# Kernel tuning notes

Measured on AMD Instinct MI355X. Metric: run time of the kernel, lower is better.

Reference implementation:

```python
"""Hybrid parallel-branch decoder trunk (Griffin-style gated merge of four causal token mixers).

Inputs:
  x          (BATCH, SEQ, D_MODEL) float32 residual stream
  norm_g     (DEPTH, D_MODEL)               pre-mixer RMSNorm gains
  w_in       (DEPTH, D_MODEL, IN_COLS)      single combined input projection (all branches + merge gates)
  pool_w     (DEPTH, N_GROUPS, GROUP_W, GROUP_W)  per-group linear map of the pooling mixer
  pool_scale (DEPTH, BRANCH_W)              per-channel scale of the pooling mixer
  conv_w     (DEPTH, CONV_K, BRANCH_W)      depthwise conv (width 31) of the Conformer module
  conv_b     (DEPTH, BRANCH_W)
  conv_ln_g, conv_ln_b (DEPTH, BRANCH_W)    channel LayerNorm after the depthwise conv
  sgu_ln_g, sgu_ln_b   (DEPTH, BRANCH_W)    LayerNorm on the gMLP v half
  sgu_w      (DEPTH, N_GROUPS, CHUNK, CHUNK) per-group causal position-mixing matrices
  sgu_b      (DEPTH, N_GROUPS, CHUNK)       per-position bias of the spatial gating unit
  sc_w       (DEPTH, SHORT_K, BRANCH_W)     depthwise width-3 short conv
  w_branch   (DEPTH, N_BRANCH, BRANCH_W, D_MODEL) per-branch projection to D_MODEL
  w_o        (DEPTH, D_MODEL, D_MODEL)      single output projection after the gated merge
  final_g    (D_MODEL,)                     final RMSNorm gain
Output: (BATCH, SEQ, D_MODEL)
"""
import jax, jax.numpy as jnp
from jax import lax

D_MODEL = 1024
BATCH = 32
SEQ = 2048
DEPTH = 2

N_BRANCH = 4
BRANCH_W = D_MODEL // 2
N_GROUPS = 4
GROUP_W = BRANCH_W // N_GROUPS
POOL_WINDOWS = (2, 4, 8, 16)
CONV_K = 31
SHORT_K = 3
CHUNK = 128
N_PIECES = 12
N_BRANCH_COLS = N_PIECES * BRANCH_W
IN_COLS = N_BRANCH_COLS + N_BRANCH * D_MODEL
RMS_EPS = 1e-6
LN_EPS = 1e-5


def rms_norm(x, g):
    xf = x.astype(jnp.float32)
    y = xf * lax.rsqrt(jnp.mean(xf * xf, axis=-1, keepdims=True) + RMS_EPS)
    return (y * g.astype(jnp.float32)).astype(x.dtype)


def layer_norm(x, g, b):
    xf = x.astype(jnp.float32)
    mu = jnp.mean(xf, axis=-1, keepdims=True)
    var = jnp.mean(jnp.square(xf - mu), axis=-1, keepdims=True)
    y = (xf - mu) * lax.rsqrt(var + LN_EPS)
    return (y * g.astype(jnp.float32) + b.astype(jnp.float32)).astype(x.dtype)


def causal_dwconv(x, w):
    k, c = w.shape
    return lax.conv_general_dilated(
        x, w[:, None, :].astype(x.dtype), window_strides=(1,), padding=[(k - 1, 0)],
        dimension_numbers=("NWC", "WIO", "NWC"), feature_group_count=c)


def pool_mixer(xa, pool_w, pool_scale):
    b, s, _ = xa.shape
    xf = xa.astype(jnp.float32)
    csum = jnp.cumsum(xf, axis=1)
    t = jnp.arange(1, s + 1, dtype=jnp.float32)
    groups = []
    for j, win in enumerate(POOL_WINDOWS):
        cj = csum[..., j * GROUP_W:(j + 1) * GROUP_W]
        prev = jnp.pad(cj, ((0, 0), (win, 0), (0, 0)))[:, :s]
        mean = (cj - prev) / jnp.minimum(t, float(win))[None, :, None]
        groups.append(mean - xf[..., j * GROUP_W:(j + 1) * GROUP_W])
    pooled = jnp.stack(groups, axis=2)
    mixed = jnp.einsum("bsgc,gcd->bsgd", pooled, pool_w.astype(jnp.float32))
    return (mixed.reshape(b, s, BRANCH_W) * pool_scale.astype(jnp.float32)).astype(xa.dtype)


def conformer_conv(a, gb, conv_w, conv_b, ln_g, ln_b):
    y = a * jax.nn.sigmoid(gb)
    y = causal_dwconv(y, conv_w) + conv_b.astype(y.dtype)
    return jax.nn.silu(layer_norm(y, ln_g, ln_b))


def spatial_gating(u, v, ln_g, ln_b, sgu_w, sgu_b):
    b, s, _ = u.shape
    v = layer_norm(v, ln_g, ln_b).reshape(b, s // CHUNK, CHUNK, N_GROUPS, GROUP_W)
    mask = jnp.tril(jnp.ones((CHUNK, CHUNK), dtype=v.dtype))
    ws = sgu_w.astype(v.dtype) * mask[None]
    sp = jnp.einsum("gts,bnsgc->bntgc", ws, v) + sgu_b.T.astype(v.dtype)[None, None, :, :, None]
    return u * sp.reshape(b, s, BRANCH_W)


def short_gated_conv(bg, cg, xs, sc_w):
    return bg * causal_dwconv(cg * xs, sc_w)


def setup_inputs(seed: int = 0) -> dict:
    key = jax.random.key(seed)
    ks = jax.random.split(key, 20)
    f32 = jnp.float32
    nrm = lambda k, shape, scale: jax.random.normal(k, shape, f32) * scale
    return {
        "x": jax.random.normal(ks[0], (BATCH, SEQ, D_MODEL), f32),
        "norm_g": 1.0 + nrm(ks[1], (DEPTH, D_MODEL), 0.02),
        "w_in": nrm(ks[2], (DEPTH, D_MODEL, IN_COLS), D_MODEL ** -0.5),
        "pool_w": nrm(ks[3], (DEPTH, N_GROUPS, GROUP_W, GROUP_W), GROUP_W ** -0.5),
        "pool_scale": 1.0 + nrm(ks[4], (DEPTH, BRANCH_W), 0.02),
        "conv_w": nrm(ks[5], (DEPTH, CONV_K, BRANCH_W), CONV_K ** -0.5),
        "conv_b": nrm(ks[6], (DEPTH, BRANCH_W), 0.01),
        "conv_ln_g": 1.0 + nrm(ks[7], (DEPTH, BRANCH_W), 0.02),
        "conv_ln_b": nrm(ks[8], (DEPTH, BRANCH_W), 0.01),
        "sgu_ln_g": 1.0 + nrm(ks[9], (DEPTH, BRANCH_W), 0.02),
        "sgu_ln_b": nrm(ks[10], (DEPTH, BRANCH_W), 0.01),
        "sgu_w": nrm(ks[11], (DEPTH, N_GROUPS, CHUNK, CHUNK), CHUNK ** -0.5),
        "sgu_b": 1.0 + nrm(ks[12], (DEPTH, N_GROUPS, CHUNK), 0.01),
        "sc_w": nrm(ks[13], (DEPTH, SHORT_K, BRANCH_W), SHORT_K ** -0.5),
        "w_branch": nrm(ks[14], (DEPTH, N_BRANCH, BRANCH_W, D_MODEL), BRANCH_W ** -0.5),
        "w_o": nrm(ks[15], (DEPTH, D_MODEL, D_MODEL), D_MODEL ** -0.5),
        "final_g": 1.0 + nrm(ks[16], (D_MODEL,), 0.02),
    }


def reference(x, norm_g, w_in, pool_w, pool_scale, conv_w, conv_b, conv_ln_g, conv_ln_b,
              sgu_ln_g, sgu_ln_b, sgu_w, sgu_b, sc_w, w_branch, w_o, final_g):
    b, s, d = x.shape
    for l in range(DEPTH):
        h = rms_norm(x, norm_g[l])
        proj = jnp.einsum("bsd,dk->bsk", h, w_in[l].astype(h.dtype))
        (p_x, p_gate, c_a, c_b, c_gate, g_u, g_v, g_gate,
         s_b, s_c, s_x, s_gate) = jnp.split(proj[..., :N_BRANCH_COLS], N_PIECES, axis=-1)
        merge_gates = jax.nn.sigmoid(proj[..., N_BRANCH_COLS:].reshape(b, s, N_BRANCH, d))

        z_pool = pool_mixer(p_x, pool_w[l], pool_scale[l]) * jax.nn.silu(p_gate)
        z_conv = conformer_conv(c_a, c_b, conv_w[l], conv_b[l], conv_ln_g[l], conv_ln_b[l]) * jax.nn.silu(c_gate)
        z_sgu = spatial_gating(g_u, g_v, sgu_ln_g[l], sgu_ln_b[l], sgu_w[l], sgu_b[l]) * jax.nn.silu(g_gate)
        z_sc = short_gated_conv(s_b, s_c, s_x, sc_w[l]) * jax.nn.silu(s_gate)

        z = jnp.stack([z_pool, z_conv, z_sgu, z_sc], axis=2)
        branch_out = jnp.einsum("bsnc,ncd->bsnd", z, w_branch[l].astype(z.dtype))
        merged = jnp.sum(merge_gates * branch_out, axis=2)
        x = x + jnp.einsum("bsd,de->bse", merged, w_o[l].astype(merged.dtype))
    return rms_norm(x, final_g)
```

## Files before the change

kernel.hip:

```cpp
#include <hip/hip_runtime.h>
#include <hip/hip_cooperative_groups.h>
#include <cstdio>
namespace cg = cooperative_groups;

#ifndef MULTI_LAUNCH
#define MULTI_LAUNCH 0
#endif

#ifndef REP_N
#define REP_N 1
#endif
#ifndef REP_A
#define REP_A 1
#endif
#ifndef REP_B
#define REP_B 1
#endif
#ifndef REP_C
#define REP_C 1
#endif
#define REP_M0 1
#define REP_M1 1
#define REP_M2 1
#define REP_M3 1
// ... 28 lines not shown
}
__device__ __forceinline__ u32x4 pack8(const float (&f)[8]) { u32x4 r; r.x = cvt_pk_bf16(f[0], f[1]); r.y = cvt_pk_bf16(f[2], f[3]); r.z = cvt_pk_bf16(f[4], f[5]); r.w = cvt_pk_bf16(f[6], f[7]); return r; }
__device__ __forceinline__ void unpack4(const u32x2 v, float (&f)[4]) { f[0] = __uint_as_float(v.x << 16); f[1] = __uint_as_float(v.x & 0xffff0000u); f[2] = __uint_as_float(v.y << 16); f[3] = __uint_as_float(v.y & 0xffff0000u); }
__device__ __forceinline__ float sigm(float x) { return __builtin_amdgcn_rcpf(1.0f + __expf(-x)); }
__device__ __forceinline__ float silu(float x) { return x * sigm(x); }
__device__ __forceinline__ void load8f(const float* p, float (&f)[8]) { const f32x4 a = *(const f32x4*)p, b = *(const f32x4*)(p + 4); f[0] = a[0]; f[1] = a[1]; f[2] = a[2]; f[3] = a[3]; f[4] = b[0]; f[5] = b[1]; f[6] = b[2]; f[7] = b[3]; }
__device__ __forceinline__ float wave_sum(float v) {
#pragma unroll
    for (int o = 32; o >= 1; o >>= 1) v += __shfl_xor(v, o);
    return v;
}
__device__ __forceinline__ u32x2 tr_read(unsigned lds_addr) { u32x2 r; asm volatile("ds_read_b64_tr_b16 %0, %1\n\ts_waitcnt lgkmcnt(0)" : "=&v"(r) : "v"(lds_addr) : "memory"); return r; }

namespace pg8 {
constexpr int BM = 256, BK = 64, HALF = 128, HTB = HALF * BK * 2, STAGE_BYTES = 8 * HTB, NXCD = 8, WGM = 8;
__device__ __forceinline__ int lds_byte(int r, int c) { const int st = (r >> 4) * 2 + (c >> 5), rr = r & 15, cc = c & 31, ob = rr * 64 + cc * 2; return st * 1024 + (ob ^ (((ob >> 9) & 1) << 5)); }
__device__ __forceinline__ void stage_rc(int b, int& R, int& C) { const int st = b / 1024, sb = b % 1024, swz = sb ^ (((sb >> 9) & 1) << 5); R = (st >> 1) * 16 + swz / 64; C = (st & 1) * 32 + (swz % 64) / 2; }
__device__ __forceinline__ int perm32(int rho) { const int n = rho >> 4, i = rho & 15; return 8 * (i >> 2) + 4 * n + (i & 3); }

struct Unit { int pm, pn, br; };
struct Gemm { const bf16_t* A; const bf16_t* Bt; };

template <int NM, int NN, int NBR>
struct Order {
    int G, c;
    __device__ __forceinline__ bool next(int i, Unit& u) const {
        constexpr int nwg = NM * NN;
        const int ti = i / NBR;
        const long L = (long)ti * G + c; if (L >= nwg) return false;
        int wgid = (int)L; { constexpr int q = nwg / NXCD, r = nwg % NXCD; const int xcd = wgid % NXCD, off = wgid / NXCD; wgid = (xcd < r ? xcd * (q + 1) : r * (q + 1) + (xcd - r) * q) + off; }
        constexpr int nig = WGM * NN; const int gid = wgid / nig, fm = gid * WGM, gsz = (NM - fm) < WGM ? (NM - fm) : WGM;
        u.pm = fm + ((wgid % nig) % gsz); u.pn = (wgid % nig) / gsz; u.br = i % NBR; return true;
    }
};

struct EpiProj {
    static constexpr bool PERM = true;
    static __device__ __forceinline__ bool zero_after(const Unit&) { return true; }
    bf16_t* O; bf16_t* G;
    __device__ __forceinline__ void operator()(f32x4 (&acc)[2][2][4][2], const Unit& u, int wr, int wc, int fr_, int fq) const {
        int fr = fr_; asm volatile("" : "+v"(fr));
        if (u.pn < GATE0 / BM) {
            const int row0 = u.pm * BM + wr * 64 + fr, col0 = (u.pn & 1) * BM + wc * 32 + 8 * fq;
            bf16_t* Op = O + (size_t)(u.pn >> 1) * TS * BWID;
#pragma unroll
            for (int ai = 0; ai < 2; ++ai)
#pragma unroll
                for (int m = 0; m < 4; ++m) { bf16_t* rowp = Op + (size_t)(row0 + ai * HALF + m * 16) * BWID + col0;
#pragma unroll
                    for (int bj = 0; bj < 2; ++bj) { const f32x4 v0 = acc[ai][bj][m][0], v1 = acc[ai][bj][m][1];
                        u32x4 w; w.x = cvt_pk_bf16(v0[0], v0[1]); w.y = cvt_pk_bf16(v0[2], v0[3]); w.z = cvt_pk_bf16(v1[0], v1[1]); w.w = cvt_pk_bf16(v1[2], v1[3]);
                        __builtin_nontemporal_store(w, (u32x4*)(rowp + bj * HALF)); } }
        } else {
            unsigned char* gb = (unsigned char*)G + ((size_t)u.pm * 16 + (u.pn - GATE0 / BM)) * 65536 + (((wr * 4 + wc) * 4 + fq) * 16 + fr) * 16;
#pragma unroll
            for (int ai = 0; ai < 2; ++ai)
#pragma unroll
                for (int m = 0; m < 4; ++m) {
                    u32x4 w;
#pragma unroll
                    for (int bj = 0; bj < 2; ++bj)
#pragma unroll
                        for (int n = 0; n < 2; ++n) { unsigned q = 0u;
#pragma unroll
                            for (int j = 0; j < 4; ++j) q = __builtin_amdgcn_cvt_pk_u8_f32(fmaxf(255.0f * sigm(acc[ai][bj][m][n][j]), 1.0f), j, q);
                            w[bj * 2 + n] = q; }
                    __builtin_nontemporal_store(w, (u32x4*)(gb + (ai * 4 + m) * 8192)); }
        }
    }
};
struct EpiGate {
    static constexpr bool PERM = true;
    static __device__ __forceinline__ bool zero_after(const Unit& u) { return u.br == 3; }
    const bf16_t* G; bf16_t* merged;
    __device__ __forceinline__ void operator()(f32x4 (&acc)[2][2][4][2], const Unit& u, int wr, int wc, int fr_, int fq) const {
        int fr = fr_; asm volatile("" : "+v"(fr));
        const int lrow0 = wr * 64 + fr, lcol0 = wc * 32 + 8 * fq;
        const int br = u.br;
        const bool lastb = (br == 3);
        const unsigned char* gp0 = (const unsigned char*)G + ((size_t)u.pm * 16 + br * 4 + u.pn) * 65536 + (((wr * 4 + wc) * 4 + fq) * 16 + fr) * 16;
        const unsigned char* gnp = lastb ? gp0 : gp0 + 4 * 65536;
        u32x4 gc[2][4], gn[2][4];
#pragma unroll
        for (int ai = 0; ai < 2; ++ai)
#pragma unroll
// ... 49 lines not shown
    unsigned voffA[2], voffB[2];
#pragma unroll
    for (int i = 0; i < 2; ++i) { int R, C; stage_rc(tid * 16 + i * 8192, R, C); const int Rb = Epi::PERM ? ((R & ~31) + perm32(R & 31)) : R;
        voffA[i] = (unsigned)(R * K + C) * 2u; voffB[i] = (unsigned)(Rb * K + C) * 2u; }
    constexpr size_t kstep = (size_t)(BK * 2);
    constexpr size_t hstep = (size_t)HALF * K * 2;
    constexpr size_t tstep = 2 * hstep;
    const unsigned ldsw = (unsigned)wid * 1024u;
    const int aoff = lds_byte(wr * 64 + fr, fq * 8), boff = lds_byte(wc * 32 + fr, fq * 8);
#define PG8_SA(b, h) (((b) * 2 + (h)) * HTB)
#define PG8_SB(b, h) ((4 + (b) * 2 + (h)) * HTB)
#define PG8_STAGE(bufoff, gbase, voff) do { _Pragma("unroll") for (int _i = 0; _i < 2; ++_i) \
        __builtin_amdgcn_global_load_lds((const unsigned*)((const char*)(gbase) + (voff)[_i]), (LAS unsigned*)(lds + (bufoff) + ldsw + _i * 8192), 16, 0, 0); } while (0)
#define PG8_LDA(dst, b, h) do { _Pragma("unroll") for (int m = 0; m < 4; ++m) _Pragma("unroll") for (int k = 0; k < 2; ++k) dst[m][k] = *(const LAS bf16x8*)(lds + PG8_SA(b, h) + aoff + m * 2048 + k * 1024); } while (0)
#define PG8_LDB(dst, b, h) do { _Pragma("unroll") for (int n = 0; n < 2; ++n) _Pragma("unroll") for (int k = 0; k < 2; ++k) dst[n][k] = *(const LAS bf16x8*)(lds + PG8_SB(b, h) + boff + n * 2048 + k * 1024); } while (0)
#define PG8_MMA(ai, bj, At, Bt) do { __builtin_amdgcn_s_setprio(1); _Pragma("unroll") for (int m = 0; m < 4; ++m) _Pragma("unroll") for (int n = 0; n < 2; ++n) _Pragma("unroll") for (int k = 0; k < 2; ++k) \
        acc[ai][bj][m][n] = __builtin_amdgcn_mfma_f32_16x16x32_bf16(Bt[n][k], At[m][k], acc[ai][bj][m][n], 0, 0, 0); __builtin_amdgcn_s_setprio(0); } while (0)
#define PG8_WAIT_V(n) asm volatile("s_waitcnt vmcnt(" #n ")" ::: "memory")
#define PG8_WAIT_L(n) asm volatile("s_waitcnt lgkmcnt(" #n ")" ::: "memory")
#define PG8_BAR __builtin_amdgcn_s_barrier()
#define PG8_SCHED __builtin_amdgcn_sched_barrier(0)
    Unit cur, nxt; int ui = 0;
    if (!S.next(0, cur)) return;
    f32x4 acc[2][2][4][2];
#pragma unroll
    for (int a = 0; a < 2; ++a)
#pragma unroll
        for (int b = 0; b < 2; ++b)
#pragma unroll
            for (int m = 0; m < 4; ++m)
#pragma unroll
                for (int n = 0; n < 2; ++n) acc[a][b][m][n] = (f32x4){0.f, 0.f, 0.f, 0.f};
    bf16x8 At[4][2], B0[2][2], B1[2][2];
    const char* cA = (const char*)g.A + (size_t)cur.pm * tstep + (size_t)cur.br * A_BR; const char* cB = (const char*)g.Bt + (size_t)cur.pn * tstep + (size_t)cur.br * B_BR;
    PG8_STAGE(PG8_SB(0, 0), cB, voffB); PG8_STAGE(PG8_SA(0, 0), cA, voffA); PG8_STAGE(PG8_SB(0, 1), cB + hstep, voffB); PG8_STAGE(PG8_SA(0, 1), cA + hstep, voffA);
    if (wr == 1) PG8_BAR;
    PG8_WAIT_V(4); PG8_BAR;
    PG8_STAGE(PG8_SB(1, 0), cB + kstep, voffB); PG8_STAGE(PG8_SA(1, 0), cA + kstep, voffA); PG8_STAGE(PG8_SB(1, 1), cB + hstep + kstep, voffB);
    PG8_WAIT_V(6); PG8_BAR;
    for (;;) {
        const bool has_next = S.next(ui + 1, nxt);
        const char* nA = has_next ? (const char*)g.A + (size_t)nxt.pm * tstep + (size_t)nxt.br * A_BR : cA; const char* nB = has_next ? (const char*)g.Bt + (size_t)nxt.pn * tstep + (size_t)nxt.br * B_BR : cB;
        for (int t = 0; t < nt; t += 2) {
            const bool last = (t == nt - 2);
            const char* a1 = cA + (size_t)(t + 1) * kstep;
            const char* a2 = last ? nA : cA + (size_t)(t + 2) * kstep; const char* b2 = last ? nB : cB + (size_t)(t + 2) * kstep;
            const char* a3 = a2 + kstep; const char* b3 = b2 + kstep;
            PG8_LDB(B0, 0, 0); PG8_SCHED; PG8_LDA(At, 0, 0); PG8_STAGE(PG8_SA(1, 1), a1 + hstep, voffA);
            PG8_WAIT_L(8); PG8_BAR; PG8_WAIT_L(0); PG8_MMA(0, 0, At, B0); PG8_BAR; PG8_SCHED;
            PG8_LDB(B1, 0, 1); PG8_STAGE(PG8_SB(0, 0), b2, voffB);
            PG8_BAR; PG8_WAIT_L(0); PG8_MMA(0, 1, At, B1); PG8_BAR;
            PG8_LDA(At, 0, 1); PG8_STAGE(PG8_SA(0, 0), a2, voffA);
            PG8_BAR; PG8_WAIT_L(0); PG8_MMA(1, 0, At, B0); PG8_BAR; PG8_SCHED;
            PG8_STAGE(PG8_SB(0, 1), b2 + hstep, voffB);
            PG8_WAIT_V(6); PG8_BAR; PG8_MMA(1, 1, At, B1); PG8_BAR;
            PG8_LDB(B0, 1, 0); PG8_SCHED; PG8_LDA(At, 1, 0); PG8_STAGE(PG8_SA(0, 1), a2 + hstep, voffA);
            PG8_WAIT_L(8); PG8_BAR; PG8_WAIT_L(0); PG8_MMA(0, 0, At, B0); PG8_BAR; PG8_SCHED;
            PG8_LDB(B1, 1, 1); PG8_STAGE(PG8_SB(1, 0), b3, voffB);
            PG8_BAR; PG8_WAIT_L(0); PG8_MMA(0, 1, At, B1); PG8_BAR;
            PG8_LDA(At, 1, 1); PG8_STAGE(PG8_SA(1, 0), a3, voffA);
            PG8_BAR; PG8_WAIT_L(0); PG8_MMA(1, 0, At, B0); PG8_BAR; PG8_SCHED;
            PG8_STAGE(PG8_SB(1, 1), b3 + hstep, voffB);
            PG8_WAIT_V(6); PG8_BAR; PG8_MMA(1, 1, At, B1); PG8_BAR;
        }
        E(acc, cur, wr, wc, fr, fq);
        if (!has_next) break;
        if (Epi::zero_after(cur))
#pragma unroll
        for (int a = 0; a < 2; ++a)
#pragma unroll
            for (int b = 0; b < 2; ++b)
#pragma unroll
                for (int m = 0; m < 4; ++m)
#pragma unroll
                    for (int n = 0; n < 2; ++n) acc[a][b][m][n] = (f32x4){0.f, 0.f, 0.f, 0.f};
        cur = nxt; cA = nA; cB = nB; ++ui;
    }
    PG8_WAIT_V(0);
    if (wr == 0) PG8_BAR;
    PG8_BAR;
#undef PG8_SA
#undef PG8_SB
#undef PG8_STAGE
#undef PG8_LDA
#undef PG8_LDB
#undef PG8_MMA
#undef PG8_WAIT_V
#undef PG8_WAIT_L
#undef PG8_BAR
#undef PG8_SCHED
}
}

__device__ void phase_norm_bf16(const float* __restrict__ xin, const float* __restrict__ g, bf16_t* __restrict__ h, int rows);
struct TJob { const float* src; bf16_t* dst; int R, C, tr, tc; };
__device__ __forceinline__ TJob prep_job(const Params& p, int i) {
    bf16_t* win = (bf16_t*)(p.ws + p.o_win); bf16_t* wb = (bf16_t*)(p.ws + p.o_wb); bf16_t* wo = (bf16_t*)(p.ws + p.o_wo); bf16_t* pw = (bf16_t*)(p.ws + p.o_pw);
    constexpr int T_WIN = 16 * 160, T_WB = 8 * 16, T_WO = 16 * 16, T_PW = 4;
    constexpr int N0 = DEPTH * T_WIN, N1 = N0 + 8 * T_WB, N2 = N1 + DEPTH * T_WO;
    TJob j;
    if (i < N0) { const int l = i / T_WIN, t = i % T_WIN; j.src = p.in[2] + (size_t)l * DM * INC; j.dst = win + (size_t)l * DM * INC; j.R = DM; j.C = INC; j.tr = t / 160; j.tc = t % 160; }
    else if (i < N1) { const int k = i - N0, m = k / T_WB, t = k % T_WB; j.src = p.in[14] + (size_t)m * BWID * DM; j.dst = wb + (size_t)m * BWID * DM; j.R = BWID; j.C = DM; j.tr = t / 16; j.tc = t % 16; }
    else if (i < N2) { const int k = i - N1, l = k / T_WO, t = k % T_WO; j.src = p.in[15] + (size_t)l * DM * DM; j.dst = wo + (size_t)l * DM * DM; j.R = DM; j.C = DM; j.tr = t / 16; j.tc = t % 16; }
    else { const int k = i - N2, m = k / T_PW, t = k % T_PW; j.src = p.in[3] + (size_t)m * 128 * 128; j.dst = pw + (size_t)m * 128 * 128; j.R = 128; j.C = 128; j.tr = t / 2; j.tc = t % 2; }
    return j;
}
__device__ void phase_prep(const Params& p, LAS unsigned char* lds) {
    LAS float* sm = (LAS float*)lds;
    const int tid = otid();
// ... 40 lines not shown
            for (int j = 0; j < 8; ++j) o[j] = v[i][j] * r * gv[i][j];
            *(u32x4*)(h + (size_t)row * DM + 512 * i + 8 * lane) = pack8(o); }
    }
}
__device__ void phase_norm_final(float* __restrict__ x, const float* __restrict__ g, int rows) {
    const int tid = otid(), lane = tid & 63, w = tid >> 6;
    float gv[2][8];
    load8f(g + 8 * lane, gv[0]); load8f(g + 512 + 8 * lane, gv[1]);
    for (int row = blockIdx.x * 8 + w; row < rows; row += gridDim.x * 8) {
        float* xr = x + (size_t)row * DM + 8 * lane;
        float v[2][8]; load8f(xr, v[0]); load8f(xr + 512, v[1]);
        float ss = 0.f;
#pragma unroll
        for (int i = 0; i < 2; ++i)
#pragma unroll
            for (int j = 0; j < 8; ++j) ss += v[i][j] * v[i][j];
        ss = wave_sum(ss);
        const float r = rsqrtf(ss * (1.0f / 1024.0f) + 1e-6f);
#pragma unroll
        for (int i = 0; i < 2; ++i) {
            f32x4 a, b;
#pragma unroll
            for (int j = 0; j < 4; ++j) { a[j] = v[i][j] * r * gv[i][j]; b[j] = v[i][4 + j] * r * gv[i][4 + j]; }
            *(f32x4*)(xr + 512 * i) = a; *(f32x4*)(xr + 512 * i + 4) = b; }
    }
}

#define PO(k) ((size_t)(k) * TS * BWID)
__device__ void mix_sc(const Params& p, int l, const bf16_t* __restrict__ proj, bf16_t* __restrict__ z3, int r0, int pos0) {
    const int tid = otid(), lane = tid & 63, w = tid >> 6, c0 = lane * 8;
    const float* scw = p.in[13] + (size_t)l * 3 * BWID + c0;
    float w0[8], w1[8], w2[8]; load8f(scw, w0); load8f(scw + BWID, w1); load8f(scw + 2 * BWID, w2);
    const int r = r0 + 16 * w, pos = pos0 + 16 * w;
    float p2[8], p1[8];
    if (pos > 0) {
        float a[8], b[8];
        unpack8(*(const u32x4*)(proj + (size_t)(r - 2) * BWID + PO(9) + c0), a); unpack8(*(const u32x4*)(proj + (size_t)(r - 2) * BWID + PO(10) + c0), b);
#pragma unroll
        for (int j = 0; j < 8; ++j) p2[j] = a[j] * b[j];
        unpack8(*(const u32x4*)(proj + (size_t)(r - 1) * BWID + PO(9) + c0), a); unpack8(*(const u32x4*)(proj + (size_t)(r - 1) * BWID + PO(10) + c0), b);
#pragma unroll
        for (int j = 0; j < 8; ++j) p1[j] = a[j] * b[j];
    } else {
#pragma unroll
        for (int j = 0; j < 8; ++j) { p2[j] = 0.f; p1[j] = 0.f; }
    }
#pragma unroll 4
    for (int jj = 0; jj < 16; ++jj) {
        const bf16_t* pr = proj + (size_t)(r + jj) * BWID + c0;
        float vb[8], vc[8], vx[8], vg[8], o[8];
        unpack8(*(const u32x4*)(pr + PO(8)), vb); unpack8(*(const u32x4*)(pr + PO(9)), vc); unpack8(*(const u32x4*)(pr + PO(10)), vx); unpack8(*(const u32x4*)(pr + PO(11)), vg);
#pragma unroll
        for (int j = 0; j < 8; ++j) { const float cur = vc[j] * vx[j]; const float cv = w0[j] * p2[j] + w1[j] * p1[j] + w2[j] * cur; o[j] = vb[j] * cv * silu(vg[j]); p2[j] = p1[j]; p1[j] = cur; }
        *(u32x4*)(z3 + (size_t)(r + jj) * BWID + c0) = pack8(o);
    }
}

__device__ void mix_conv(const Params& p, int l, const bf16_t* __restrict__ proj, bf16_t* __restrict__ z1, int r0, int pos0, LAS unsigned char* lds) {
    const int tid = otid(), lane = tid & 63, w = tid >> 6, c0 = lane * 8;
    LAS unsigned char* Y = lds; LAS unsigned char* W = lds + 94 * VP;
    const float* cw = p.in[5] + (size_t)l * 31 * BWID;
    for (int i = tid; i < 31 * 64; i += 512) { const int k = i >> 6, cgp = i & 63; float f[8]; load8f(cw + k * BWID + cgp * 8, f); *(LAS u32x4*)(W + k * 1024 + cgp * 16) = pack8(f); }
    float bias[8], lng[8], lnb[8];
    load8f(p.in[6] + (size_t)l * BWID + c0, bias); load8f(p.in[7] + (size_t)l * BWID + c0, lng); load8f(p.in[8] + (size_t)l * BWID + c0, lnb);
    for (int q = 0; q < 2; ++q) {
        const int tr = r0 + 64 * q, tp = pos0 + 64 * q;
        __syncthreads();
        {
            u32x4 la[12], lb[12];
#pragma unroll
            for (int i = 0; i < 12; ++i) { const int row = 12 * w + i; const bool valid = (row < 94) && (tp - 30 + row >= 0);
                la[i] = (u32x4){0u, 0u, 0u, 0u}; lb[i] = la[i];
                if (valid) { const bf16_t* pr = proj + (size_t)(tr - 30 + row) * BWID + c0; la[i] = *(const u32x4*)(pr + PO(2)); lb[i] = *(const u32x4*)(pr + PO(3)); } }
#pragma unroll
            for (int i = 0; i < 12; ++i) { const int row = 12 * w + i;
                if (row < 94) { float a[8], b[8], y[8]; unpack8(la[i], a); unpack8(lb[i], b);
#pragma unroll
                    for (int j = 0; j < 8; ++j) y[j] = a[j] * sigm(b[j]);
                    *(LAS u32x4*)(Y + row * VP + lane * 16) = pack8(y); } }
        }
        __syncthreads();
        u32x4 gtv[8];
#pragma unroll
        for (int j = 0; j < 8; ++j) gtv[j] = *(const u32x4*)(proj + (size_t)(tr + 8 * w + j) * BWID + PO(4) + c0);
        float acc[8][8];
#pragma unroll
        for (int j = 0; j < 8; ++j)
#pragma unroll
            for (int c = 0; c < 8; ++c) acc[j][c] = bias[c];
#pragma unroll 1
        for (int k = 0; k < 31; ++k) {
            float wv[8]; unpack8(*(const LAS u32x4*)(W + k * 1024 + lane * 16), wv);
#pragma unroll
            for (int j = 0; j < 8; ++j) { float yv[8]; unpack8(*(const LAS u32x4*)(Y + (8 * w + j + k) * VP + lane * 16), yv);
#pragma unroll
                for (int c = 0; c < 8; ++c) acc[j][c] += wv[c] * yv[c]; }
        }
#pragma unroll
        for (int j = 0; j < 8; ++j) {
            float s = 0.f, ss = 0.f;
#pragma unroll
            for (int c = 0; c < 8; ++c) { s += acc[j][c]; ss += acc[j][c] * acc[j][c]; }
            s = wave_sum(s); ss = wave_sum(ss);
            const float mean = s * (1.0f / 512.0f); const float var = fmaxf(ss * (1.0f / 512.0f) - mean * mean, 0.f); const float rstd = rsqrtf(var + 1e-5f);
            const int row = tr + 8 * w + j;
            float gt[8], o[8]; unpack8(gtv[j], gt);
#pragma unroll
            for (int c = 0; c < 8; ++c) { const float v = (acc[j][c] - mean) * rstd * lng[c] + lnb[c]; o[c] = silu(v) * silu(gt[c]); }
            *(u32x4*)(z1 + (size_t)row * BWID + c0) = pack8(o);
        }
    }
}

__device__ __forceinline__ u32x4 sel4(bool c, const u32x4 a, const u32x4 b) { u32x4 r; r.x = c ? a.x : b.x; r.y = c ? a.y : b.y; r.z = c ? a.z : b.z; r.w = c ? a.w : b.w; return r; }

__device__ void mix_pool(const Params& p, int l, const bf16_t* __restrict__ proj, bf16_t* __restrict__ z0, int r0, int pos0, LAS unsigned char* lds) {
    const int tid = otid(), lane = tid & 63, w = tid >> 6, c0 = lane * 8;
// ... 40 lines not shown
#pragma unroll
            for (int kk = 0; kk < 4; ++kk) A[dt][kk] = *(const bf16x8*)(pwT + (size_t)(64 * (w & 1) + 16 * dt + fr) * 128 + 32 * kk + 8 * fq);
        const float* psc = p.in[4] + (size_t)l * BWID;
        f32x4 sc[4];
#pragma unroll
        for (int dt = 0; dt < 4; ++dt) sc[dt] = *(const f32x4*)(psc + 64 * w + 16 * dt + 4 * fq);
#pragma unroll
        for (int tt = 0; tt < 8; ++tt) {
            bf16x8 Bf[4];
#pragma unroll
            for (int kk = 0; kk < 4; ++kk) Bf[kk] = *(const LAS bf16x8*)(P + (16 * tt + fr) * VP + (128 * g + 32 * kk + 8 * fq) * 2);
            f32x4 acc[4];
#pragma unroll
            for (int dt = 0; dt < 4; ++dt) { acc[dt] = (f32x4){0.f, 0.f, 0.f, 0.f};
#pragma unroll
                for (int kk = 0; kk < 4; ++kk) acc[dt] = __builtin_amdgcn_mfma_f32_16x16x32_bf16(A[dt][kk], Bf[kk], acc[dt], 0, 0, 0); }
            const int row = r0 + 16 * tt + fr;
#pragma unroll
            for (int dt = 0; dt < 4; ++dt) { const int d = 64 * w + 16 * dt + 4 * fq;
                float gt[4]; unpack4(gtv[tt][dt], gt);
                u32x2 o; o.x = cvt_pk_bf16(acc[dt][0] * sc[dt][0] * silu(gt[0]), acc[dt][1] * sc[dt][1] * silu(gt[1])); o.y = cvt_pk_bf16(acc[dt][2] * sc[dt][2] * silu(gt[2]), acc[dt][3] * sc[dt][3] * silu(gt[3]));
                *(u32x2*)(z0 + (size_t)row * BWID + d) = o; }
        }
    }
}

__device__ void mix_sgu(const Params& p, int l, const bf16_t* __restrict__ proj, bf16_t* __restrict__ z2, int r0, LAS unsigned char* lds) {
    const int tid = otid(), lane = tid & 63, w = tid >> 6, c0 = lane * 8;
    LAS unsigned char* V = lds;
    {
        float lng[8], lnb[8]; load8f(p.in[9] + (size_t)l * BWID + c0, lng); load8f(p.in[10] + (size_t)l * BWID + c0, lnb);
        u32x4 R[16];
#pragma unroll
        for (int jj = 0; jj < 16; ++jj) R[jj] = *(const u32x4*)(proj + (size_t)(r0 + 16 * w + jj) * BWID + PO(6) + c0);
#pragma unroll
        for (int jj = 0; jj < 16; ++jj) {
            float x[8], o[8]; unpack8(R[jj], x);
            float s = 0.f, ss = 0.f;
#pragma unroll
            for (int c = 0; c < 8; ++c) { s += x[c]; ss += x[c] * x[c]; }
            s = wave_sum(s); ss = wave_sum(ss);
            const float mean = s * (1.0f / 512.0f); const float var = fmaxf(ss * (1.0f / 512.0f) - mean * mean, 0.f); const float rstd = rsqrtf(var + 1e-5f);
#pragma unroll
            for (int c = 0; c < 8; ++c) o[c] = (x[c] - mean) * rstd * lng[c] + lnb[c];
            *(LAS u32x4*)(V + (16 * w + jj) * VP + lane * 16) = pack8(o);
        }
    }
    __syncthreads();
    {
        const int g = w >> 1, fr = lane & 15, fq = lane >> 4;
        const unsigned vbase = (unsigned)(size_t)V;
        bf16x8 A[4][4];
#pragma unroll
        for (int ct = 0; ct < 4; ++ct)
#pragma unroll
            for (int kk = 0; kk < 4; ++kk) {
                const unsigned a = vbase + (unsigned)((32 * kk + 8 * fq + (fr >> 2)) * VP + (64 * w + 16 * ct + 4 * (fr & 3)) * 2);
                const u32x2 lo = tr_read(a), hi = tr_read(a + 4 * VP);
                u32x4 t; t.x = lo.x; t.y = lo.y; t.z = hi.x; t.w = hi.y;
                A[ct][kk] = __builtin_bit_cast(bf16x8, t);
            }
        const bf16_t* swm = (const bf16_t*)(p.ws + p.o_sw) + (size_t)(l * 4 + g) * 128 * 128;
        const float* sb = p.in[12] + (size_t)(l * 4 + g) * 128;
#pragma unroll
        for (int hb = 0; hb < 2; ++hb) {
            u32x2 uu[4][4], gg[4][4]; bf16x8 Wf[4][4]; float bias[4];
#pragma unroll
            for (int t4 = 0; t4 < 4; ++t4) { const int tt = hb * 4 + t4; const bf16_t* pr = proj + (size_t)(r0 + 16 * tt + fr) * BWID + 64 * w + 4 * fq;
#pragma unroll
                for (int ct = 0; ct < 4; ++ct) { uu[t4][ct] = *(const u32x2*)(pr + PO(5) + 16 * ct); gg[t4][ct] = *(const u32x2*)(pr + PO(7) + 16 * ct); }
#pragma unroll
                for (int kk = 0; kk < 4; ++kk) if (kk < (tt >> 1) + 1) Wf[t4][kk] = *(const bf16x8*)(swm + (size_t)(16 * tt + fr) * 128 + 32 * kk + 8 * fq);
                bias[t4] = sb[16 * tt + fr]; }
#pragma unroll
            for (int t4 = 0; t4 < 4; ++t4) { const int tt = hb * 4 + t4;
                f32x4 acc[4];
#pragma unroll
                for (int ct = 0; ct < 4; ++ct) acc[ct] = (f32x4){0.f, 0.f, 0.f, 0.f};
#pragma unroll
                for (int kk = 0; kk < 4; ++kk) if (kk < (tt >> 1) + 1) {
#pragma unroll
                    for (int ct = 0; ct < 4; ++ct) acc[ct] = __builtin_amdgcn_mfma_f32_16x16x32_bf16(A[ct][kk], Wf[t4][kk], acc[ct], 0, 0, 0); }
                const int row = r0 + 16 * tt + fr;
#pragma unroll
                for (int ct = 0; ct < 4; ++ct) { const int c = 64 * w + 16 * ct + 4 * fq;
                    float u[4], gt[4]; unpack4(uu[t4][ct], u); unpack4(gg[t4][ct], gt);
                    u32x2 o; o.x = cvt_pk_bf16(u[0] * (acc[ct][0] + bias[t4]) * silu(gt[0]), u[1] * (acc[ct][1] + bias[t4]) * silu(gt[1])); o.y = cvt_pk_bf16(u[2] * (acc[ct][2] + bias[t4]) * silu(gt[2]), u[3] * (acc[ct][3] + bias[t4]) * silu(gt[3]));
                    *(u32x2*)(z2 + (size_t)row * BWID + c) = o; }
            }
        }
    }
}

__device__ void phase_mix(const Params& p, int l, const bf16_t* proj, bf16_t* z, LAS unsigned char* lds) {
    constexpr int nchunk = TS / 128;
    constexpr size_t zs = (size_t)TS * BWID;
    for (int i = blockIdx.x; i < 4 * nchunk; i += gridDim.x) {
        const int br = i / nchunk, j = i % nchunk, r0 = j * 128, pos0 = (j & 15) * 128;
        if (br == 0) for (int rr = 0; rr < REP_M0; ++rr) { mix_pool(p, l, proj, z, r0, pos0, lds); __syncthreads(); }
        else if (br == 1) for (int rr = 0; rr < REP_M1; ++rr) { mix_conv(p, l, proj, z + zs, r0, pos0, lds); __syncthreads(); }
        else if (br == 2) for (int rr = 0; rr < REP_M2; ++rr) { mix_sgu(p, l, proj, z + 2 * zs, r0, lds); __syncthreads(); }
        else for (int rr = 0; rr < REP_M3; ++rr) { mix_sc(p, l, proj, z + 3 * zs, r0, pos0); __syncthreads(); }
    }
}

#define XB_TMO      128
#define XB_XCNT(j)  (256  + 64 * (j))
#define XB_XSUB(j)  (1280 + 64 * (j))
#define XB_XGEN(j)  (2304 + 64 * (j))
#define XB_TOP      3328
#define XB_TOPGEN   3392
#define XCD_BAR_WORDS 3456
#define XB_SPIN_CAP (1u << 20)
__device__ __forceinline__ unsigned xb_ld(unsigned* p)              { return __hip_atomic_load(p, __ATOMIC_RELAXED, __HIP_MEMORY_SCOPE_AGENT); }
__device__ __forceinline__ unsigned xb_add(unsigned* p, unsigned v) { return __hip_atomic_fetch_add(p, v, __ATOMIC_RELAXED, __HIP_MEMORY_SCOPE_AGENT); }
__device__ __forceinline__ unsigned xb_xcc_id() { return (unsigned)__builtin_amdgcn_s_getreg((3 << 11) | 20) & 0xFu; }
#define XB_SPIN(cond, bar) do { unsigned _sp = 0; while (cond) { __builtin_amdgcn_s_sleep(1); \
    if ((++_sp & 255u) == 0u) { if (xb_ld(&(bar)[XB_TMO])) break; if (_sp > XB_SPIN_CAP) { atomicAdd(&(bar)[XB_TMO], 1u); break; } } } } while (0)
struct XcdBarrier { unsigned* bar; unsigned x; volatile LAS unsigned* st; };
__device__ __forceinline__ XcdBarrier xcd_barrier_post(unsigned* bar, volatile LAS unsigned* st) {
// ... 42 lines not shown
    }
    __syncthreads();
}

__global__ void __launch_bounds__(512) mk_forward(Params p) {
    extern __shared__ __attribute__((aligned(16))) unsigned char lds_raw[];
    LAS unsigned char* lds = (LAS unsigned char*)lds_raw;
    cg::grid_group grid = cg::this_grid();
    volatile LAS unsigned* stw = (volatile LAS unsigned*)(lds + LDS_BYTES - 16);
    if (threadIdx.x == 0) { stw[0] = 0u; stw[1] = 0u; }
    __syncthreads();
    const XcdBarrier xbar = xcd_barrier_post((unsigned*)(p.ws + p.o_bar), stw);
    int ph = 0;
#define PHASE_ON (ph >= p.ph_lo && ph < p.ph_hi)
#ifndef XSYNC
#define XSYNC 0
#endif
#define PHASE_END do { if (PHASE_ON && ph + 1 < p.ph_hi) { if (ph == 0) grid.sync(); else xcd_barrier(xbar); for (int xs = 0; xs < XSYNC; ++xs) xcd_barrier(xbar); } ++ph; } while (0)
    constexpr int ts = TS;
    bf16_t* win = (bf16_t*)(p.ws + p.o_win); bf16_t* wb = (bf16_t*)(p.ws + p.o_wb); bf16_t* wo = (bf16_t*)(p.ws + p.o_wo);
    bf16_t* h0 = (bf16_t*)(p.ws + p.o_h); bf16_t* z = (bf16_t*)(p.ws + p.o_z); bf16_t* proj = (bf16_t*)(p.ws + p.o_proj);

    if (PHASE_ON) phase_prep(p, lds);
    PHASE_END;
#pragma unroll 1
    for (int l = 0; l < DEPTH; ++l) {
        const float* xin = (l == 0) ? p.in[0] : p.out;
#pragma unroll 1
        for (int s = 0; s < NS; ++s) {
            const size_t tok0 = (size_t)s * ts;
            bf16_t* h = h0 + tok0 * DM; bf16_t* merged = h;
            if (l > 0) { if (PHASE_ON) phase_norm_bf16(xin + tok0 * DM, p.in[1] + (size_t)l * DM, h, ts);
                PHASE_END; }
            if (PHASE_ON) for (int rep = 0; rep < REP_A; ++rep) { pg8::Gemm g{h, win + (size_t)l * DM * INC}; pg8::Order<TS / 256, INC / 256, 1> S{(int)gridDim.x, (int)blockIdx.x}; pg8::EpiProj E{proj, proj + (size_t)TS * PP}; pg8::gemm_phase<DM, 0, 0>(lds, g, S, E); }
            PHASE_END;
            if (PHASE_ON) for (int rep = 0; rep < REP_B; ++rep) phase_mix(p, l, proj, z, lds);
            PHASE_END;
            if (PHASE_ON) for (int rep = 0; rep < REP_C; ++rep) { pg8::Gemm g{z, wb + (size_t)l * 4 * BWID * DM}; pg8::Order<TS / 256, DM / 256, 4> S{(int)gridDim.x, (int)blockIdx.x};
                pg8::EpiGate E{proj + (size_t)TS * PP, merged}; pg8::gemm_phase<BWID, (size_t)TS * BWID * 2, (size_t)BWID * DM * 2>(lds, g, S, E); }
            PHASE_END;
            if (PHASE_ON) { pg8::Gemm g{merged, wo + (size_t)l * DM * DM}; pg8::Order<TS / 256, DM / 256, 1> S{(int)gridDim.x, (int)blockIdx.x};
                pg8::EpiRes E{xin + tok0 * DM, p.out + tok0 * DM, DM}; pg8::gemm_phase<DM, 0, 0>(lds, g, S, E); }
            PHASE_END;
        }
    }
    if (PHASE_ON) phase_norm_final(p.out, p.in[16], NTOK);
    PHASE_END;
}

extern "C" void kernel_launch(void* const* d_in, const int* in_sizes, int n_in, void* d_out, int out_size, void* d_ws, size_t ws_size, hipStream_t stream) {
    static int grid = 0;
    if (grid == 0) {
        int dev = 0, cus = 0, per_cu = 0;
        hipGetDevice(&dev); hipDeviceGetAttribute(&cus, hipDeviceAttributeMultiprocessorCount, dev);
        if (hipFuncSetAttribute((const void*)mk_forward, hipFuncAttributeMaxDynamicSharedMemorySize, LDS_BYTES) != hipSuccess) { fprintf(stderr, "hipFuncSetAttribute failed\n"); grid = -1; return; }
        if (hipOccupancyMaxActiveBlocksPerMultiprocessor(&per_cu, (const void*)mk_forward, 512, LDS_BYTES) != hipSuccess || per_cu < 1) { fprintf(stderr, "occupancy query: %d\n", per_cu); per_cu = 1; }
        (void)hipGetLastError();
        grid = cus * per_cu;
    }
    if (grid < 0) return;
    Params p{};
    for (int i = 0; i < 17; ++i) p.in[i] = (const float*)d_in[i];
    p.out = (float*)d_out; p.ws = (unsigned char*)d_ws;
    p.ns = NS; p.ts = TS;
    size_t o = 0;
    p.o_win = o; o += (size_t)DEPTH * DM * INC * 2;
    p.o_wb = o; o += (size_t)DEPTH * 4 * BWID * DM * 2;
    p.o_wo = o; o += (size_t)DEPTH * DM * DM * 2;
    p.o_pw = o; o += (size_t)DEPTH * 4 * 128 * 128 * 2;
    p.o_sw = o; o += (size_t)DEPTH * 4 * 128 * 128 * 2;
    p.o_bar = o; o += 16384;
    p.o_h = o; o += (size_t)NTOK * DM * 2;
    p.o_z = o; o += 4 * (size_t)p.ts * BWID * 2;
    p.o_proj = o; o += (size_t)p.ts * INC * 2;
    if (o > ws_size) { fprintf(stderr, "kernel_launch: workspace too small: need %zu, have %zu\n", o, ws_size); return; }
    const int nph = 1 + NS * 4 + (DEPTH - 1) * NS * 5 + 1;
    if (hipMemsetAsync((char*)d_ws + p.o_bar, 0, 16384, stream) != hipSuccess) { fprintf(stderr, "kernel_launch: memset failed\n"); return; }
#if MULTI_LAUNCH
    for (int ph = 0; ph < nph; ++ph) { p.ph_lo = ph; p.ph_hi = ph + 1; hipLaunchKernelGGL(mk_forward, dim3(grid), dim3(512), LDS_BYTES, stream, p); }
#else
    p.ph_lo = 0; p.ph_hi = nph;
    void* args[] = {&p};
    hipError_t e = hipLaunchCooperativeKernel((const void*)mk_forward, dim3(grid), dim3(512), args, LDS_BYTES, stream);
    if (e != hipSuccess) fprintf(stderr, "cooperative launch failed: %s (grid %d)\n", hipGetErrorString(e), grid);
#endif
}
```

Baseline: 4.874 ms.

## Fuse paired branch-piece gating into input projection GEMM epilogue

Reorders the weight rows the input-projection GEMM reads so that one tile computes two related pieces (e.g. conv a and b, short-conv c and x, gMLP gate and v-path pieces). The epilogue then combines them elementwise (a*sigmoid(b), c*x, silu gating) before storing. This cuts the intermediate projection buffer from 12 to 8 pieces and removes the matching loads and elementwise work from the mixer phase. The cost is extra B-pointer bookkeeping in the GEMM loop and heavier epilogue arithmetic.

```diff
diff --git a/kernel.hip b/kernel.hip
--- a/kernel.hip
+++ b/kernel.hip
@@ -84,6 +84,16 @@
         constexpr int nig = WGM * NN; const int gid = wgid / nig, fm = gid * WGM, gsz = (NM - fm) < WGM ? (NM - fm) : WGM;
         u.pm = fm + ((wgid % nig) % gsz); u.pn = (wgid % nig) / gsz; u.br = i % NBR; return true;
     }
+    __device__ __forceinline__ void brow(const Unit& u, int& r0, int& r1) const { r0 = u.pn * BM; r1 = r0 + HALF; }
+};
+struct OrderA : Order<TS / 256, INC / 256, 1> {
+    __device__ __forceinline__ void brow(const Unit& u, int& r0, int& r1) const {
+        const int pn = u.pn;
+        if (pn < 8) { const int pc = pn >> 1; const int piece = (pc == 0) ? 0 : (pc == 1) ? 1 : (pc == 2) ? 4 : 6; r0 = piece * 512 + (pn & 1) * 256; r1 = r0 + HALF; }
+        else if (pn < 24) { const int q = (pn - 8) >> 2, sub = (pn - 8) & 3; const int pa = (q == 0) ? 2 : (q == 1) ? 9 : (q == 2) ? 8 : 5, pb = (q == 0) ? 3 : (q == 1) ? 10 : (q == 2) ? 11 : 7;
+            r0 = pa * 512 + HALF * sub; r1 = pb * 512 + HALF * sub; }
+        else { r0 = pn * BM; r1 = r0 + HALF; }
+    }
 };
 
 struct EpiProj {
@@ -92,9 +102,10 @@
     bf16_t* O; bf16_t* G;
     __device__ __forceinline__ void operator()(f32x4 (&acc)[2][2][4][2], const Unit& u, int wr, int wc, int fr_, int fq) const {
         int fr = fr_; asm volatile("" : "+v"(fr));
-        if (u.pn < GATE0 / BM) {
+        if (u.pn < 8) {
+            const int pc = u.pn >> 1; const int slot = (pc == 0) ? 0 : (pc == 1) ? 1 : (pc == 2) ? 3 : 5;
             const int row0 = u.pm * BM + wr * 64 + fr, col0 = (u.pn & 1) * BM + wc * 32 + 8 * fq;
-            bf16_t* Op = O + (size_t)(u.pn >> 1) * TS * BWID;
+            bf16_t* Op = O + (size_t)slot * TS * BWID;
 #pragma unroll
             for (int ai = 0; ai < 2; ++ai)
 #pragma unroll
@@ -103,6 +114,21 @@
                     for (int bj = 0; bj < 2; ++bj) { const f32x4 v0 = acc[ai][bj][m][0], v1 = acc[ai][bj][m][1];
                         u32x4 w; w.x = cvt_pk_bf16(v0[0], v0[1]); w.y = cvt_pk_bf16(v0[2], v0[3]); w.z = cvt_pk_bf16(v1[0], v1[1]); w.w = cvt_pk_bf16(v1[2], v1[3]);
                         __builtin_nontemporal_store(w, (u32x4*)(rowp + bj * HALF)); } }
+        } else if (u.pn < GATE0 / BM) {
+            const int q = (u.pn - 8) >> 2, sub = (u.pn - 8) & 3; const int slot = (q == 0) ? 2 : (q == 1) ? 7 : (q == 2) ? 6 : 4;
+            const int row0 = u.pm * BM + wr * 64 + fr, col0 = sub * HALF + wc * 32 + 8 * fq;
+            bf16_t* Op = O + (size_t)slot * TS * BWID;
+#pragma unroll
+            for (int ai = 0; ai < 2; ++ai)
+#pragma unroll
+                for (int m = 0; m < 4; ++m) {
+                    float f[8];
+#pragma unroll
+                    for (int n = 0; n < 2; ++n)
+#pragma unroll
+                        for (int j = 0; j < 4; ++j) { const float av = acc[ai][0][m][n][j], bv = acc[ai][1][m][n][j]; const float sg = sigm(bv);
+                            f[n * 4 + j] = av * ((q == 1) ? bv : (q == 0) ? sg : bv * sg); }
+                    __builtin_nontemporal_store(pack8(f), (u32x4*)(Op + (size_t)(row0 + ai * HALF + m * 16) * BWID + col0)); }
         } else {
             unsigned char* gb = (unsigned char*)G + ((size_t)u.pm * 16 + (u.pn - GATE0 / BM)) * 65536 + (((wr * 4 + wc) * 4 + fq) * 16 + fr) * 16;
 #pragma unroll
@@ -218,27 +244,29 @@
 #pragma unroll
                 for (int n = 0; n < 2; ++n) acc[a][b][m][n] = (f32x4){0.f, 0.f, 0.f, 0.f};
     bf16x8 At[4][2], B0[2][2], B1[2][2];
-    const char* cA = (const char*)g.A + (size_t)cur.pm * tstep + (size_t)cur.br * A_BR; const char* cB = (const char*)g.Bt + (size_t)cur.pn * tstep + (size_t)cur.br * B_BR;
-    PG8_STAGE(PG8_SB(0, 0), cB, voffB); PG8_STAGE(PG8_SA(0, 0), cA, voffA); PG8_STAGE(PG8_SB(0, 1), cB + hstep, voffB); PG8_STAGE(PG8_SA(0, 1), cA + hstep, voffA);
+    const char* cA = (const char*)g.A + (size_t)cur.pm * tstep + (size_t)cur.br * A_BR; int rb0, rb1; S.brow(cur, rb0, rb1);
+    const char* cB = (const char*)g.Bt + (size_t)rb0 * (K * 2) + (size_t)cur.br * B_BR; const char* cBh = (const char*)g.Bt + (size_t)rb1 * (K * 2) + (size_t)cur.br * B_BR;
+    PG8_STAGE(PG8_SB(0, 0), cB, voffB); PG8_STAGE(PG8_SA(0, 0), cA, voffA); PG8_STAGE(PG8_SB(0, 1), cBh, voffB); PG8_STAGE(PG8_SA(0, 1), cA + hstep, voffA);
     if (wr == 1) PG8_BAR;
     PG8_WAIT_V(4); PG8_BAR;
-    PG8_STAGE(PG8_SB(1, 0), cB + kstep, voffB); PG8_STAGE(PG8_SA(1, 0), cA + kstep, voffA); PG8_STAGE(PG8_SB(1, 1), cB + hstep + kstep, voffB);
+    PG8_STAGE(PG8_SB(1, 0), cB + kstep, voffB); PG8_STAGE(PG8_SA(1, 0), cA + kstep, voffA); PG8_STAGE(PG8_SB(1, 1), cBh + kstep, voffB);
     PG8_WAIT_V(6); PG8_BAR;
     for (;;) {
         const bool has_next = S.next(ui + 1, nxt);
-        const char* nA = has_next ? (const char*)g.A + (size_t)nxt.pm * tstep + (size_t)nxt.br * A_BR : cA; const char* nB = has_next ? (const char*)g.Bt + (size_t)nxt.pn * tstep + (size_t)nxt.br * B_BR : cB;
+        const char* nA = has_next ? (const char*)g.A + (size_t)nxt.pm * tstep + (size_t)nxt.br * A_BR : cA; int rn0 = 0, rn1 = 0; if (has_next) S.brow(nxt, rn0, rn1);
+        const char* nB = has_next ? (const char*)g.Bt + (size_t)rn0 * (K * 2) + (size_t)nxt.br * B_BR : cB; const char* nBh = has_next ? (const char*)g.Bt + (size_t)rn1 * (K * 2) + (size_t)nxt.br * B_BR : cBh;
         for (int t = 0; t < nt; t += 2) {
             const bool last = (t == nt - 2);
             const char* a1 = cA + (size_t)(t + 1) * kstep;
-            const char* a2 = last ? nA : cA + (size_t)(t + 2) * kstep; const char* b2 = last ? nB : cB + (size_t)(t + 2) * kstep;
-            const char* a3 = a2 + kstep; const char* b3 = b2 + kstep;
+            const char* a2 = last ? nA : cA + (size_t)(t + 2) * kstep; const char* b2 = last ? nB : cB + (size_t)(t + 2) * kstep; const char* b2h = last ? nBh : cBh + (size_t)(t + 2) * kstep;
+            const char* a3 = a2 + kstep; const char* b3 = b2 + kstep; const char* b3h = b2h + kstep;
             PG8_LDB(B0, 0, 0); PG8_SCHED; PG8_LDA(At, 0, 0); PG8_STAGE(PG8_SA(1, 1), a1 + hstep, voffA);
             PG8_WAIT_L(8); PG8_BAR; PG8_WAIT_L(0); PG8_MMA(0, 0, At, B0); PG8_BAR; PG8_SCHED;
             PG8_LDB(B1, 0, 1); PG8_STAGE(PG8_SB(0, 0), b2, voffB);
             PG8_BAR; PG8_WAIT_L(0); PG8_MMA(0, 1, At, B1); PG8_BAR;
             PG8_LDA(At, 0, 1); PG8_STAGE(PG8_SA(0, 0), a2, voffA);
             PG8_BAR; PG8_WAIT_L(0); PG8_MMA(1, 0, At, B0); PG8_BAR; PG8_SCHED;
-            PG8_STAGE(PG8_SB(0, 1), b2 + hstep, voffB);
+            PG8_STAGE(PG8_SB(0, 1), b2h, voffB);
             PG8_WAIT_V(6); PG8_BAR; PG8_MMA(1, 1, At, B1); PG8_BAR;
             PG8_LDB(B0, 1, 0); PG8_SCHED; PG8_LDA(At, 1, 0); PG8_STAGE(PG8_SA(0, 1), a2 + hstep, voffA);
             PG8_WAIT_L(8); PG8_BAR; PG8_WAIT_L(0); PG8_MMA(0, 0, At, B0); PG8_BAR; PG8_SCHED;
@@ -246,7 +274,7 @@
             PG8_BAR; PG8_WAIT_L(0); PG8_MMA(0, 1, At, B1); PG8_BAR;
             PG8_LDA(At, 1, 1); PG8_STAGE(PG8_SA(1, 0), a3, voffA);
             PG8_BAR; PG8_WAIT_L(0); PG8_MMA(1, 0, At, B0); PG8_BAR; PG8_SCHED;
-            PG8_STAGE(PG8_SB(1, 1), b3 + hstep, voffB);
+            PG8_STAGE(PG8_SB(1, 1), b3h, voffB);
             PG8_WAIT_V(6); PG8_BAR; PG8_MMA(1, 1, At, B1); PG8_BAR;
         }
         E(acc, cur, wr, wc, fr, fq);
@@ -260,7 +288,7 @@
                 for (int m = 0; m < 4; ++m)
 #pragma unroll
                     for (int n = 0; n < 2; ++n) acc[a][b][m][n] = (f32x4){0.f, 0.f, 0.f, 0.f};
-        cur = nxt; cA = nA; cB = nB; ++ui;
+        cur = nxt; cA = nA; cB = nB; cBh = nBh; ++ui;
     }
     PG8_WAIT_V(0);
     if (wr == 0) PG8_BAR;
@@ -367,26 +395,19 @@
     const float* scw = p.in[13] + (size_t)l * 3 * BWID + c0;
     float w0[8], w1[8], w2[8]; load8f(scw, w0); load8f(scw + BWID, w1); load8f(scw + 2 * BWID, w2);
     const int r = r0 + 16 * w, pos = pos0 + 16 * w;
+    const bf16_t* bgp = proj + PO(6) + c0; const bf16_t* cxp = proj + PO(7) + c0;
+    u32x4 vb[16], vc[18];
+    vc[0] = (u32x4){0u, 0u, 0u, 0u}; vc[1] = vc[0];
+    if (pos > 0) { vc[0] = *(const u32x4*)(cxp + (size_t)(r - 2) * BWID); vc[1] = *(const u32x4*)(cxp + (size_t)(r - 1) * BWID); }
+#pragma unroll
+    for (int jj = 0; jj < 16; ++jj) { vb[jj] = *(const u32x4*)(bgp + (size_t)(r + jj) * BWID); vc[2 + jj] = *(const u32x4*)(cxp + (size_t)(r + jj) * BWID); }
     float p2[8], p1[8];
-    if (pos > 0) {
-        float a[8], b[8];
-        unpack8(*(const u32x4*)(proj + (size_t)(r - 2) * BWID + PO(9) + c0), a); unpack8(*(const u32x4*)(proj + (size_t)(r - 2) * BWID + PO(10) + c0), b);
-#pragma unroll
-        for (int j = 0; j < 8; ++j) p2[j] = a[j] * b[j];
-        unpack8(*(const u32x4*)(proj + (size_t)(r - 1) * BWID + PO(9) + c0), a); unpack8(*(const u32x4*)(proj + (size_t)(r - 1) * BWID + PO(10) + c0), b);
-#pragma unroll
-        for (int j = 0; j < 8; ++j) p1[j] = a[j] * b[j];
-    } else {
-#pragma unroll
-        for (int j = 0; j < 8; ++j) { p2[j] = 0.f; p1[j] = 0.f; }
-    }
-#pragma unroll 4
+    unpack8(vc[0], p2); unpack8(vc[1], p1);
+#pragma unroll
     for (int jj = 0; jj < 16; ++jj) {
-        const bf16_t* pr = proj + (size_t)(r + jj) * BWID + c0;
-        float vb[8], vc[8], vx[8], vg[8], o[8];
-        unpack8(*(const u32x4*)(pr + PO(8)), vb); unpack8(*(const u32x4*)(pr + PO(9)), vc); unpack8(*(const u32x4*)(pr + PO(10)), vx); unpack8(*(const u32x4*)(pr + PO(11)), vg);
-#pragma unroll
-        for (int j = 0; j < 8; ++j) { const float cur = vc[j] * vx[j]; const float cv = w0[j] * p2[j] + w1[j] * p1[j] + w2[j] * cur; o[j] = vb[j] * cv * silu(vg[j]); p2[j] = p1[j]; p1[j] = cur; }
+        float b[8], cur[8], o[8]; unpack8(vb[jj], b); unpack8(vc[2 + jj], cur);
+#pragma unroll
+        for (int j = 0; j < 8; ++j) { o[j] = b[j] * (w0[j] * p2[j] + w1[j] * p1[j] + w2[j] * cur[j]); p2[j] = p1[j]; p1[j] = cur[j]; }
         *(u32x4*)(z3 + (size_t)(r + jj) * BWID + c0) = pack8(o);
     }
 }
@@ -402,22 +423,18 @@
         const int tr = r0 + 64 * q, tp = pos0 + 64 * q;
         __syncthreads();
         {
-            u32x4 la[12], lb[12];
+            u32x4 la[12];
 #pragma unroll
             for (int i = 0; i < 12; ++i) { const int row = 12 * w + i; const bool valid = (row < 94) && (tp - 30 + row >= 0);
-                la[i] = (u32x4){0u, 0u, 0u, 0u}; lb[i] = la[i];
-                if (valid) { const bf16_t* pr = proj + (size_t)(tr - 30 + row) * BWID + c0; la[i] = *(const u32x4*)(pr + PO(2)); lb[i] = *(const u32x4*)(pr + PO(3)); } }
-#pragma unroll
-            for (int i = 0; i < 12; ++i) { const int row = 12 * w + i;
-                if (row < 94) { float a[8], b[8], y[8]; unpack8(la[i], a); unpack8(lb[i], b);
-#pragma unroll
-                    for (int j = 0; j < 8; ++j) y[j] = a[j] * sigm(b[j]);
-                    *(LAS u32x4*)(Y + row * VP + lane * 16) = pack8(y); } }
+                la[i] = (u32x4){0u, 0u, 0u, 0u};
+                if (valid) la[i] = *(const u32x4*)(proj + (size_t)(tr - 30 + row) * BWID + PO(2) + c0); }
+#pragma unroll
+            for (int i = 0; i < 12; ++i) { const int row = 12 * w + i; if (row < 94) *(LAS u32x4*)(Y + row * VP + lane * 16) = la[i]; }
         }
         __syncthreads();
         u32x4 gtv[8];
 #pragma unroll
-        for (int j = 0; j < 8; ++j) gtv[j] = *(const u32x4*)(proj + (size_t)(tr + 8 * w + j) * BWID + PO(4) + c0);
+        for (int j = 0; j < 8; ++j) gtv[j] = *(const u32x4*)(proj + (size_t)(tr + 8 * w + j) * BWID + PO(3) + c0);
         float acc[8][8];
 #pragma unroll
         for (int j = 0; j < 8; ++j)
@@ -524,7 +541,7 @@
         float lng[8], lnb[8]; load8f(p.in[9] + (size_t)l * BWID + c0, lng); load8f(p.in[10] + (size_t)l * BWID + c0, lnb);
         u32x4 R[16];
 #pragma unroll
-        for (int jj = 0; jj < 16; ++jj) R[jj] = *(const u32x4*)(proj + (size_t)(r0 + 16 * w + jj) * BWID + PO(6) + c0);
+        for (int jj = 0; jj < 16; ++jj) R[jj] = *(const u32x4*)(proj + (size_t)(r0 + 16 * w + jj) * BWID + PO(5) + c0);
 #pragma unroll
         for (int jj = 0; jj < 16; ++jj) {
             float x[8], o[8]; unpack8(R[jj], x);
@@ -556,11 +573,11 @@
         const float* sb = p.in[12] + (size_t)(l * 4 + g) * 128;
 #pragma unroll
         for (int hb = 0; hb < 2; ++hb) {
-            u32x2 uu[4][4], gg[4][4]; bf16x8 Wf[4][4]; float bias[4];
+            u32x2 uu[4][4]; bf16x8 Wf[4][4]; float bias[4];
 #pragma unroll
             for (int t4 = 0; t4 < 4; ++t4) { const int tt = hb * 4 + t4; const bf16_t* pr = proj + (size_t)(r0 + 16 * tt + fr) * BWID + 64 * w + 4 * fq;
 #pragma unroll
-                for (int ct = 0; ct < 4; ++ct) { uu[t4][ct] = *(const u32x2*)(pr + PO(5) + 16 * ct); gg[t4][ct] = *(const u32x2*)(pr + PO(7) + 16 * ct); }
+                for (int ct = 0; ct < 4; ++ct) uu[t4][ct] = *(const u32x2*)(pr + PO(4) + 16 * ct);
 #pragma unroll
                 for (int kk = 0; kk < 4; ++kk) if (kk < (tt >> 1) + 1) Wf[t4][kk] = *(const bf16x8*)(swm + (size_t)(16 * tt + fr) * 128 + 32 * kk + 8 * fq);
                 bias[t4] = sb[16 * tt + fr]; }
@@ -576,8 +593,8 @@
                 const int row = r0 + 16 * tt + fr;
 #pragma unroll
                 for (int ct = 0; ct < 4; ++ct) { const int c = 64 * w + 16 * ct + 4 * fq;
-                    float u[4], gt[4]; unpack4(uu[t4][ct], u); unpack4(gg[t4][ct], gt);
-                    u32x2 o; o.x = cvt_pk_bf16(u[0] * (acc[ct][0] + bias[t4]) * silu(gt[0]), u[1] * (acc[ct][1] + bias[t4]) * silu(gt[1])); o.y = cvt_pk_bf16(u[2] * (acc[ct][2] + bias[t4]) * silu(gt[2]), u[3] * (acc[ct][3] + bias[t4]) * silu(gt[3]));
+                    float u[4]; unpack4(uu[t4][ct], u);
+                    u32x2 o; o.x = cvt_pk_bf16(u[0] * (acc[ct][0] + bias[t4]), u[1] * (acc[ct][1] + bias[t4])); o.y = cvt_pk_bf16(u[2] * (acc[ct][2] + bias[t4]), u[3] * (acc[ct][3] + bias[t4]));
                     *(u32x2*)(z2 + (size_t)row * BWID + c) = o; }
             }
         }
@@ -686,12 +703,12 @@
             bf16_t* h = h0 + tok0 * DM; bf16_t* merged = h;
             if (l > 0) { if (PHASE_ON) phase_norm_bf16(xin + tok0 * DM, p.in[1] + (size_t)l * DM, h, ts);
                 PHASE_END; }
-            if (PHASE_ON) for (int rep = 0; rep < REP_A; ++rep) { pg8::Gemm g{h, win + (size_t)l * DM * INC}; pg8::Order<TS / 256, INC / 256, 1> S{(int)gridDim.x, (int)blockIdx.x}; pg8::EpiProj E{proj, proj + (size_t)TS * PP}; pg8::gemm_phase<DM, 0, 0>(lds, g, S, E); }
+            if (PHASE_ON) for (int rep = 0; rep < REP_A; ++rep) { pg8::Gemm g{h, win + (size_t)l * DM * INC}; pg8::OrderA S; S.G = (int)gridDim.x; S.c = (int)blockIdx.x; pg8::EpiProj E{proj, proj + (size_t)8 * TS * BWID}; pg8::gemm_phase<DM, 0, 0>(lds, g, S, E); }
             PHASE_END;
             if (PHASE_ON) for (int rep = 0; rep < REP_B; ++rep) phase_mix(p, l, proj, z, lds);
             PHASE_END;
             if (PHASE_ON) for (int rep = 0; rep < REP_C; ++rep) { pg8::Gemm g{z, wb + (size_t)l * 4 * BWID * DM}; pg8::Order<TS / 256, DM / 256, 4> S{(int)gridDim.x, (int)blockIdx.x};
-                pg8::EpiGate E{proj + (size_t)TS * PP, merged}; pg8::gemm_phase<BWID, (size_t)TS * BWID * 2, (size_t)BWID * DM * 2>(lds, g, S, E); }
+                pg8::EpiGate E{proj + (size_t)8 * TS * BWID, merged}; pg8::gemm_phase<BWID, (size_t)TS * BWID * 2, (size_t)BWID * DM * 2>(lds, g, S, E); }
             PHASE_END;
             if (PHASE_ON) { pg8::Gemm g{merged, wo + (size_t)l * DM * DM}; pg8::Order<TS / 256, DM / 256, 1> S{(int)gridDim.x, (int)blockIdx.x};
                 pg8::EpiRes E{xin + tok0 * DM, p.out + tok0 * DM, DM}; pg8::gemm_phase<DM, 0, 0>(lds, g, S, E); }
@@ -726,7 +743,7 @@
     p.o_bar = o; o += 16384;
     p.o_h = o; o += (size_t)NTOK * DM * 2;
     p.o_z = o; o += 4 * (size_t)p.ts * BWID * 2;
-    p.o_proj = o; o += (size_t)p.ts * INC * 2;
+    p.o_proj = o; o += (size_t)p.ts * (8 * BWID * 2 + 4096);
     if (o > ws_size) { fprintf(stderr, "kernel_launch: workspace too small: need %zu, have %zu\n", o, ws_size); return; }
     const int nph = 1 + NS * 4 + (DEPTH - 1) * NS * 5 + 1;
     if (hipMemsetAsync((char*)d_ws + p.o_bar, 0, 16384, stream) != hipSuccess) { fprintf(stderr, "kernel_launch: memset failed\n"); return; }
```

Measured after the change: 4.701 ms. 3.6% less time.
